# Kernel optimization log

Hardware: AMD Instinct MI355X
Metric: run time of the kernel (lower is better)

## Reference

```python
import math
import jax
import jax.numpy as jnp
from jax import lax
import numpy as np

D_MODEL = 1024
BATCH = 2
SEQ = 8192
DEPTH = 4

CTX_LEN = 256
GRID_W = 64
NORM_EPS = 1e-6
MIX_WIDTH = D_MODEL // 2

S5_WIDTH = MIX_WIDTH
S5_GROUP = 16
S5_GROUPS = S5_WIDTH // S5_GROUP
S5_STATE = 64

MLSTM_HEADS = 4
MLSTM_DV = MIX_WIDTH // MLSTM_HEADS
MLSTM_DK = MLSTM_DV // 2
MLSTM_QK = MLSTM_HEADS * MLSTM_DK
MLSTM_WIDTH = MLSTM_HEADS * MLSTM_DV
MLSTM_CHUNK = 128
MLSTM_COLS = 2 * MLSTM_QK + 2 * MLSTM_WIDTH + 4 * MLSTM_HEADS
M_INIT = -1e30

RWKV_N = 64
RWKV_WIDTH = MIX_WIDTH
RWKV_HEADS = RWKV_WIDTH // RWKV_N
RWKV_LORA_W = 64
RWKV_LORA_A = 64
RWKV_LORA_G = 128
RWKV_COLS = 3 * RWKV_WIDTH + RWKV_LORA_W + RWKV_LORA_A + RWKV_LORA_G
RWKV_GN_EPS = 64e-5

N_BRANCH = 3
D_IN = S5_WIDTH + MLSTM_COLS + RWKV_COLS + N_BRANCH * D_MODEL
MLP_HIDDEN = 4 * D_MODEL


def _split(z, sizes):
    cuts = [int(v) for v in np.cumsum(sizes)[:-1]]
    return jnp.split(z, cuts, axis=-1)


def _rmsnorm(x, g):
    xf = x.astype(jnp.float32)
    y = xf * lax.rsqrt(jnp.mean(xf * xf, axis=-1, keepdims=True) + NORM_EPS)
    return (y * g.astype(jnp.float32)).astype(x.dtype)


def _modulate(h, shift, scale):
    return h * (1.0 + scale) + shift


def _depthwise_conv3x3(z, w, b, rows, cols):
    n, l, ch = z.shape
    img = z.reshape(n, rows, cols, ch)
    out = lax.conv_general_dilated(img, w[:, :, None, :].astype(img.dtype), window_strides=(1, 1),
                                   padding='SAME', dimension_numbers=('NHWC', 'HWIO', 'NHWC'),
                                   feature_group_count=ch)
    return out.reshape(n, l, ch) + b


def _token_shift(z, mu_prev, mu_next):
    prev = jnp.pad(z[:, :-1], ((0, 0), (1, 0), (0, 0)))
    nxt = jnp.pad(z[:, 1:], ((0, 0), (0, 1), (0, 0)))
    return z + mu_prev * (prev - z) + mu_next * (nxt - z)


def _s5_discretise(a_re, a_im, log_dt, b_re, b_im):
    f32 = jnp.float32
    lam_re = jnp.minimum(a_re.astype(f32), -1e-4)
    lam_im = a_im.astype(f32)
    dt = jnp.exp(log_dt.astype(f32))[:, None]
    mag = jnp.exp(lam_re * dt)
    ar = mag * jnp.cos(lam_im * dt)
    ai = mag * jnp.sin(lam_im * dt)
    den = lam_re * lam_re + lam_im * lam_im
    nr = ar - 1.0
    cr = (nr * lam_re + ai * lam_im) / den
    ci = (ai * lam_re - nr * lam_im) / den
    b_re = b_re.astype(f32)
    b_im = b_im.astype(f32)
    br = cr[..., None] * b_re - ci[..., None] * b_im
    bi = cr[..., None] * b_im + ci[..., None] * b_re
    return ar, ai, br, bi


def _complex_affine_combine(e1, e2):
    ar1, ai1, br1, bi1 = e1
    ar2, ai2, br2, bi2 = e2
    return (ar2 * ar1 - ai2 * ai1, ar2 * ai1 + ai2 * ar1,
            ar2 * br1 - ai2 * bi1 + br2, ar2 * bi1 + ai2 * br1 + bi2)


def _s5_scan(u, ar, ai, br, bi, h0, reverse):
    n, l, _ = u.shape
    ug = u.reshape(n, l, S5_GROUPS, S5_GROUP)
    bur = jnp.einsum('blgc,gpc->blgp', ug, br)
    bui = jnp.einsum('blgc,gpc->blgp', ug, bi)
    if h0 is not None:
        hr0, hi0 = h0
        first = l - 1 if reverse else 0
        bur = bur.at[:, first].add(ar * hr0 - ai * hi0)
        bui = bui.at[:, first].add(ar * hi0 + ai * hr0)
    a_r = jnp.broadcast_to(ar, (1, l) + ar.shape)
    a_i = jnp.broadcast_to(ai, (1, l) + ai.shape)
    _, _, hr, hi = lax.associative_scan(_complex_affine_combine, (a_r, a_i, bur, bui),
                                        reverse=reverse, axis=1)
    return hr, hi


def _s5_readout(hr, hi, cr, ci):
    n, l = hr.shape[:2]
    y = jnp.einsum('blgp,gcp->blgc', hr, cr) - jnp.einsum('blgp,gcp->blgc', hi, ci)
    return y.reshape(n, l, S5_WIDTH)


def _s5_branch(uc, ul, a_re, a_im, log_dt, b_re, b_im, c_re, c_im, d_skip, w_glu, b_glu):
    f32 = jnp.float32
    uc = uc.astype(f32)
    ul = ul.astype(f32)
    d_skip = d_skip.astype(f32)
    yc = uc * d_skip
    yl = ul * d_skip
    for direction in range(2):
        reverse = direction == 1
        ar, ai, br, bi = _s5_discretise(a_re[direction], a_im[direction], log_dt[direction],
                                        b_re[direction], b_im[direction])
        cr = c_re[direction].astype(f32)
        ci = c_im[direction].astype(f32)
        hr, hi = _s5_scan(uc, ar, ai, br, bi, None, reverse)
        end = 0 if reverse else -1
        yc = yc + _s5_readout(hr, hi, cr, ci)
        hr, hi = _s5_scan(ul, ar, ai, br, bi, (hr[:, end], hi[:, end]), reverse)
        yl = yl + _s5_readout(hr, hi, cr, ci)

    def glu(y):
        z = jax.nn.gelu(y)
        return z * jax.nn.sigmoid(z @ w_glu + b_glu)

    return glu(yc), glu(yl)


def _mlstm_chunkwise(q, k, v, i_pre, f_pre, state0):
    n, h, l, dk = q.shape
    dv = v.shape[-1]
    cs = MLSTM_CHUNK
    nc = l // cs
    q = q.reshape(n, h, nc, cs, dk) * (dk ** -0.5)
    k = k.reshape(n, h, nc, cs, dk)
    v = v.reshape(n, h, nc, cs, dv)
    ig = i_pre.reshape(n, h, nc, cs)
    g = jnp.cumsum(jax.nn.log_sigmoid(f_pre).reshape(n, h, nc, cs), axis=-1)
    g_last = g[..., -1]
    a = g_last[..., None] - g + ig
    a_max = jnp.max(a, axis=-1)
    wgt = jnp.exp(a - a_max[..., None])
    c_loc = jnp.einsum('nhcs,nhcsv,nhcsk->nhcvk', wgt, v, k)
    n_loc = jnp.einsum('nhcs,nhcsk->nhck', wgt, k)

    def step(carry, inp):
        c_m, n_m, m = carry
        cl, nl, am, gl = inp
        m_new = jnp.maximum(gl + m, am)
        s_old = jnp.exp(gl + m - m_new)
        s_loc = jnp.exp(am - m_new)
        new = (s_old[..., None, None] * c_m + s_loc[..., None, None] * cl,
               s_old[..., None] * n_m + s_loc[..., None] * nl, m_new)
        return new, carry

    xs = (jnp.moveaxis(c_loc, 2, 0), jnp.moveaxis(n_loc, 2, 0),
          jnp.moveaxis(a_max, 2, 0), jnp.moveaxis(g_last, 2, 0))
    state_end, (c_in, n_in, m_in) = lax.scan(step, state0, xs)
    c_in = jnp.moveaxis(c_in, 0, 2)
    n_in = jnp.moveaxis(n_in, 0, 2)
    m_in = jnp.moveaxis(m_in, 0, 2)

    log_inter = g + m_in[..., None]
    log_intra = g[..., :, None] - g[..., None, :] + ig[..., None, :]
    order_mask = jnp.tril(jnp.ones((cs, cs), dtype=bool))
    log_intra = jnp.where(order_mask, log_intra, -jnp.inf)
    m_t = jnp.maximum(log_inter, jnp.max(log_intra, axis=-1))
    dmat = jnp.exp(log_intra - m_t[..., None])
    w_inter = jnp.exp(log_inter - m_t)
    s = jnp.einsum('nhctk,nhcsk->nhcts', q, k) * dmat
    num = (jnp.einsum('nhcts,nhcsv->nhctv', s, v)
           + w_inter[..., None] * jnp.einsum('nhctk,nhcvk->nhctv', q, c_in))
    den = jnp.sum(s, axis=-1) + w_inter * jnp.einsum('nhctk,nhck->nhct', q, n_in)
    hid = num / jnp.maximum(jnp.abs(den), jnp.exp(-m_t))[..., None]
    return hid.reshape(n, h, l, dv), state_end


def _mlstm_heads(t, d):
    n, l, _ = t.shape
    return t.reshape(n, l, -1, d).transpose(0, 2, 1, 3)


def _mlstm_features(z, conv_w, conv_b, gate_b, rows, cols):
    z = z.astype(jnp.float32)
    n, l, _ = z.shape
    qk_cols, v_cols, o_cols, g_cols = _split(z, (2 * MLSTM_QK, MLSTM_WIDTH, MLSTM_WIDTH, 4 * MLSTM_HEADS))
    qk = jax.nn.silu(_depthwise_conv3x3(qk_cols, conv_w, conv_b, rows, cols))
    q = _mlstm_heads(qk[..., :MLSTM_QK], MLSTM_DK)
    k = _mlstm_heads(qk[..., MLSTM_QK:], MLSTM_DK)
    v = _mlstm_heads(v_cols, MLSTM_DV)
    gates = (g_cols + gate_b).reshape(n, l, 4, MLSTM_HEADS).transpose(2, 0, 3, 1)

    def two_dir(fwd, bwd):
        return jnp.concatenate([fwd, jnp.flip(bwd, axis=2)], axis=0)

    return (two_dir(q, q), two_dir(k, k), two_dir(v, v),
            two_dir(gates[0], gates[1]), two_dir(gates[2], gates[3]), o_cols)


def _mlstm_branch(zc, zl, rows, conv_w, conv_b, gate_b, norm_g):
    f32 = jnp.float32
    n = zl.shape[0]
    qc, kc, vc, ic, fc, oc = _mlstm_features(zc, conv_w, conv_b, gate_b, 1, zc.shape[1])
    ql, kl, vl, il, fl, ol = _mlstm_features(zl, conv_w, conv_b, gate_b, rows, GRID_W)
    state0 = (jnp.zeros((2 * n, MLSTM_HEADS, MLSTM_DV, MLSTM_DK), f32),
              jnp.zeros((2 * n, MLSTM_HEADS, MLSTM_DK), f32),
              jnp.full((2 * n, MLSTM_HEADS), M_INIT, f32))
    hc, state_ctx = _mlstm_chunkwise(qc, kc, vc, ic, fc, state0)
    hl, _ = _mlstm_chunkwise(ql, kl, vl, il, fl, state_ctx)

    def readout(h2, o):
        hid = h2[:n] + jnp.flip(h2[n:], axis=2)
        hid = hid * lax.rsqrt(jnp.mean(hid * hid, axis=-1, keepdims=True) + NORM_EPS)
        b_, hh, l, dv = hid.shape
        hid = hid.transpose(0, 2, 1, 3).reshape(b_, l, hh * dv) * norm_g
        return hid * jax.nn.sigmoid(o)

    return readout(hc, oc), readout(hl, ol)


def _rwkv_heads(t):
    n, l, _ = t.shape
    return t.reshape(n, l, RWKV_HEADS, RWKV_N).transpose(1, 0, 2, 3)


def _rwkv_features(z, mu_prev, mu_next, w0, w_up, a0, a_up, g_up, k_k, k_a, r_k):
    z = _token_shift(z.astype(jnp.float32), mu_prev, mu_next)
    r, k, v, w_lo, a_lo, g_lo = _split(z, (RWKV_WIDTH,) * 3 + (RWKV_LORA_W, RWKV_LORA_A, RWKV_LORA_G))
    gate = jax.nn.sigmoid(g_lo) @ g_up
    kk = _rwkv_heads(k * k_k)
    kk = kk / jnp.maximum(jnp.sqrt(jnp.sum(kk * kk, axis=-1, keepdims=True)), 1e-12)
    w_lo = jnp.tanh(w_lo)
    decays, iclrs, keys = [], [], []
    for d in range(2):
        w_log = -jax.nn.softplus(-(w0[d] + w_lo @ w_up[d])) - 0.5
        decays.append(_rwkv_heads(jnp.exp(-jnp.exp(w_log))))
        a = jax.nn.sigmoid(a0[d] + a_lo @ a_up[d])
        iclrs.append(_rwkv_heads(a))
        keys.append(_rwkv_heads(k * (1.0 + (a - 1.0) * k_a)))
    r_h = _rwkv_heads(r)
    v_h = _rwkv_heads(v)
    bonus = jnp.sum(r_h * (keys[0] + keys[1]) * r_k, axis=-1, keepdims=True) * v_h
# ... rest of the reference not shown
```

## Files before the change

### kernel.hip

```cpp
#include <hip/hip_runtime.h>
#include <hip/hip_cooperative_groups.h>
#include <cstdio>
namespace cg = cooperative_groups;

#define LAS __attribute__((address_space(3)))
typedef unsigned short bf16_t;
typedef short bf16x8 __attribute__((ext_vector_type(8)));
typedef float f32x4 __attribute__((ext_vector_type(4)));
typedef unsigned u32x4 __attribute__((ext_vector_type(4)));
typedef unsigned u32x2 __attribute__((ext_vector_type(2)));

constexpr int T_TOK = 16896, SEQA = 8448, NCTX = 256;
constexpr int NLAYER = 4;
constexpr int LDS_BYTES = 143360;
constexpr size_t OFF_X = 0;
constexpr size_t OFF_H = 69206016;
constexpr size_t OFF_Z = 103809024;
constexpr size_t OFF_ZRW = OFF_Z + 69206016;
constexpr size_t OFF_MLG = 242221056;
constexpr size_t OFF_W = 243302400;
constexpr size_t OFF_YA = 281837568;
constexpr size_t OFF_YB = 299139072;
constexpr size_t OFF_YC = 316440576;
constexpr size_t OFF_F1 = 333742080;
constexpr size_t OFF_MOD = 402948096;
constexpr size_t OFF_S5P = 403243008;
constexpr size_t OFF_MLS = OFF_S5P + 4 * 589824;
constexpr size_t OFF_R2 = OFF_MLS + 16384;
constexpr size_t OFF_BAR = OFF_R2 + 34603008;
constexpr size_t WS_END = OFF_BAR + 16384;
constexpr size_t OFF_CLOC = OFF_F1;
constexpr size_t OFF_S5ST = OFF_F1 + 34873344;
constexpr size_t OFF_QKC = OFF_F1 + 43524096;
constexpr size_t OFF_ZG = OFF_R2;
constexpr size_t OFF_LORAIN = OFF_R2 + 17301504;
constexpr size_t W_MIX = 0, W_GATE = 8388608, W_GLU = 14680064, W_LORA = 15204352, W_PA = 16515072, W_PB = 17563648, W_PC = 18612224, W_OUT = 19660800, W_1 = 21757952, W_2 = 30146560;

struct Params {
    const float* in[42];
    float* out;
    unsigned char* ws;
};

typedef const __attribute__((address_space(4))) Params CParams;
__device__ __forceinline__ CParams& KPL() {
    unsigned long long a = (unsigned long long)__builtin_amdgcn_kernarg_segment_ptr();
    asm volatile("" : "+s"(a));
    return *(CParams*)a;
}
struct Ctx { int tid, bid, nb; };
__device__ __forceinline__ Ctx mkctx() { Ctx c; c.tid = threadIdx.x; c.bid = blockIdx.x; c.nb = gridDim.x; asm volatile("" : "+v"(c.tid), "+s"(c.bid), "+s"(c.nb)); return c; }
__device__ __forceinline__ float bf2f(unsigned v) { return __uint_as_float(v << 16); }
__device__ __forceinline__ float bflo(unsigned w) { return __uint_as_float(w << 16); }
__device__ __forceinline__ float bfhi(unsigned w) { return __uint_as_float(w & 0xffff0000u); }
__device__ __forceinline__ bf16_t f2bf(float f) { unsigned u = __float_as_uint(f); u += 0x7FFFu + ((u >> 16) & 1u); return (bf16_t)(u >> 16); }
__device__ __forceinline__ unsigned pk2(float lo, float hi) { return (unsigned)f2bf(lo) | ((unsigned)f2bf(hi) << 16); }
__device__ __forceinline__ void store4bf(bf16_t* p, f32x4 v) { u32x2 r; r.x = pk2(v[0], v[1]); r.y = pk2(v[2], v[3]); *(u32x2*)p = r; }
__device__ __forceinline__ float sigmoidf_(float x) { return 1.f / (1.f + __expf(-x)); }

#define DPP_F(x, ctrl, rmask) __int_as_float(__builtin_amdgcn_update_dpp(0, __float_as_int(x), ctrl, rmask, 0xF, false))
__device__ __forceinline__ float row8_sum(float x) {
    x += DPP_F(x, 0xB1, 0xF); x += DPP_F(x, 0x4E, 0xF); x += DPP_F(x, 0x141, 0xF); return x;
}
__device__ __forceinline__ float row16_sum(float x) {
    x += DPP_F(x, 0xB1, 0xF); x += DPP_F(x, 0x4E, 0xF); x += DPP_F(x, 0x141, 0xF); x += DPP_F(x, 0x140, 0xF); return x;
}
__device__ __forceinline__ float wave_sum(float x) {
// ... 132 lines not shown
            }
    }
};
}

template <class F>
__device__ __forceinline__ void run_gemm(const Ctx& cx, LAS unsigned char* lds, const bf16_t* A, const bf16_t* Bt, int N, int K, const F& f, int skip = 0) {
    pg8::Gemm g; g.A = A; g.Bt = Bt; g.M = T_TOK; g.N = N; g.K = K;
    pg8::StaticOrder S; S.init(T_TOK, N, cx.nb, cx.bid, skip);
    pg8::EpiT<F> E{f};
    pg8::gemm_phase(cx.tid, lds, g, S, E);
}

template <class E>
__device__ __forceinline__ void run_gemm_epi(const Ctx& cx, LAS unsigned char* lds, const bf16_t* A, const bf16_t* Bt, int N, int K, const E& e) {
    pg8::Gemm g; g.A = A; g.Bt = Bt; g.M = T_TOK; g.N = N; g.K = K;
    pg8::StaticOrder S; S.init(T_TOK, N, cx.nb, cx.bid);
    pg8::gemm_phase(cx.tid, lds, g, S, e);
}
__device__ __forceinline__ int row_vec(int row) { const int b = row >= SEQA ? 1 : 0; const int t = row - b * SEQA; return t < NCTX ? 2 : b; }

struct FInproj { bf16_t* za; float* mlg; bf16_t* zrw;
    __device__ __forceinline__ void operator()(int row, int col, f32x4 v) const {
        if (col < 2048) store4bf(za + (size_t)row * 2048 + col, v);
        else if (col < 2064) *(f32x4*)(mlg + (size_t)row * 16 + (col - 2048)) = v;
        else if (col < 3856) store4bf(zrw + (size_t)row * 1792 + (col - 2064), v);
    } };
struct FGlu { const bf16_t* zg; const float* bglu; bf16_t* ya;
    __device__ __forceinline__ void operator()(int row, int col, f32x4 v) const {
        const u32x2 z = *(const u32x2*)(zg + (size_t)row * 512 + col); const f32x4 b = *(const f32x4*)(bglu + col);
        f32x4 o; o[0] = bflo(z.x) * sigmoidf_(v[0] + b[0]); o[1] = bfhi(z.x) * sigmoidf_(v[1] + b[1]); o[2] = bflo(z.y) * sigmoidf_(v[2] + b[2]); o[3] = bfhi(z.y) * sigmoidf_(v[3] + b[3]);
        store4bf(ya + (size_t)row * 512 + col, o);
    } };
struct EpiLora { const float* w0; const float* a0; bf16_t* f2; bf16_t* grw;
    __device__ __forceinline__ void operator()(const f32x4 (&acc)[2][2][4][2], const pg8::Unit& u, int wr, int wc, int fr, int fq) const {
        const int row0 = u.pm * 256 + wr * 64 + fr, col0 = u.pn * 256 + wc * 32 + 4 * fq;
        const int pn = __builtin_amdgcn_readfirstlane(u.pn);
        if (pn < 8) {
            const float* bias = pn < 4 ? w0 : a0 - 1024;
#pragma unroll
            for (int bj = 0; bj < 2; ++bj)
#pragma unroll
                for (int n = 0; n < 2; ++n) {
                    const int col = col0 + bj * 128 + n * 16;
                    const f32x4 b = *(const f32x4*)(bias + col);
#pragma unroll
                    for (int ai = 0; ai < 2; ++ai)
#pragma unroll
                        for (int m = 0; m < 4; ++m) {
                            const int row = row0 + ai * 128 + m * 16; f32x4 o;
#pragma unroll
                            for (int e = 0; e < 4; ++e) { const float s = sigmoidf_(acc[ai][bj][m][n][e] + b[e]); o[e] = pn < 4 ? 1.f - __expf(-0.60653065971f * s) : s; }
                            store4bf(f2 + (size_t)row * 2048 + col, o);
                        }
                }
        } else {
#pragma unroll
            for (int ai = 0; ai < 2; ++ai)
#pragma unroll
                for (int m = 0; m < 4; ++m) { const int row = row0 + ai * 128 + m * 16;
#pragma unroll
                    for (int bj = 0; bj < 2; ++bj)
#pragma unroll
                        for (int n = 0; n < 2; ++n) store4bf(grw + (size_t)row * 512 + (col0 + bj * 128 + n * 16 - 2048), acc[ai][bj][m][n]); }
        }
    } };
struct FGate { bf16_t* g;
    __device__ __forceinline__ void operator()(int row, int col, f32x4 v) const {
        f32x4 o; o[0] = sigmoidf_(v[0]); o[1] = sigmoidf_(v[1]); o[2] = sigmoidf_(v[2]); o[3] = sigmoidf_(v[3]);
        store4bf(g + (size_t)row * 3072 + col, o);
    } };
template <int J> struct FMerge { const bf16_t* g; float* y32; bf16_t* ybf;
    __device__ __forceinline__ void operator()(int row, int col, f32x4 v) const {
        const u32x2 z = *(const u32x2*)(g + (size_t)row * 3072 + J * 1024 + col);
        f32x4 o; o[0] = bflo(z.x) * v[0]; o[1] = bfhi(z.x) * v[1]; o[2] = bflo(z.y) * v[2]; o[3] = bfhi(z.y) * v[3];
        float* yp = y32 + (size_t)row * 1024 + col;
        if (J == 0) *(f32x4*)yp = o;
        else if (J == 1) { f32x4 t = *(f32x4*)yp; *(f32x4*)yp = t + o; }
        else { f32x4 t = *(f32x4*)yp; store4bf(ybf + (size_t)row * 1024 + col, t + o); }
    } };
struct FResid { float* x; const float* modl; int chunk;
    __device__ __forceinline__ void operator()(int row, int col, f32x4 v) const {
        const f32x4 mg = *(const f32x4*)(modl + row_vec(row) * 6144 + chunk * 1024 + col);
        float* xp = x + (size_t)row * 1024 + col; f32x4 t = *(f32x4*)xp; *(f32x4*)xp = t + mg * v;
    } };
struct FMlp1 { bf16_t* hid;
// ... 246 lines not shown
        for (int jj = 0; jj < 16; ++jj) {
            const int tt = DIR ? 15 - jj : jj; const int tok = sc * 16 + tt;
            float bur = 0.f, bui = 0.f;
#pragma unroll
            for (int q = 0; q < 8; ++q) { const unsigned w = (unsigned)__builtin_amdgcn_readlane((int)ur[q], tok); const float x0 = bflo(w), x1 = bfhi(w);
                bur += br[2 * q] * x0 + br[2 * q + 1] * x1; bui += bi[2 * q] * x0 + bi[2 * q + 1] * x1; }
            const float nr = ar * hr - ai * hi + bur, ni = ar * hi + ai * hr + bui; hr = nr; hi = ni;
            hst[tt * 68 + lane] = hr; hst[1088 + tt * 68 + lane] = hi;
        }
        f32x4 a = (f32x4){0.f, 0.f, 0.f, 0.f};
        if (DIR) a = ybuf[sc * 64 + lane];
#pragma unroll
        for (int i = 0; i < 16; ++i) {
            const float xr = hst[(lane & 15) * 68 + 4 * i + (lane >> 4)], xi = hst[1088 + (lane & 15) * 68 + 4 * i + (lane >> 4)];
            a = __builtin_amdgcn_mfma_f32_16x16x4f32(xr, cbr[i], a, 0, 0, 0);
            a = __builtin_amdgcn_mfma_f32_16x16x4f32(xi, cbi[i], a, 0, 0, 0);
        }
        if (!DIR) ybuf[sc * 64 + lane] = a;
        else {
#pragma unroll
            for (int j = 0; j < 4; ++j) {
                const int row = row0 + sc * 16 + (lane >> 4) * 4 + j;
                const float u = bf2f(ZA[(size_t)row * 2048 + ch]);
                const float y = u * dsk + a[j];
                const float z = 0.5f * y * (1.f + tanhf(0.7978845608028654f * (y + 0.044715f * y * y * y)));
                ZG[(size_t)row * 512 + ch] = f2bf(z);
            }
        }
    }
}

__device__ __forceinline__ void phase_s5_final(int l, float* smf) {
    CParams& p = KPL(); const Ctx cx = mkctx();
    const int lane = cx.tid & 63, wid = cx.tid >> 6, gw = cx.bid * 8 + wid, nw = cx.nb * 8;
    const bf16_t* ZA = (const bf16_t*)(p.ws + OFF_Z);
    bf16_t* ZG = (bf16_t*)(p.ws + OFF_ZG);
    float* hst = smf + wid * 3200;
    f32x4* ybuf = (f32x4*)(hst + 2176);
    for (int item0 = gw; item0 < 8448; item0 += nw) {
        const int item = __builtin_amdgcn_readfirstlane(item0);
        const int chunk = item % 132, g = (item / 132) & 31, b = item / 4224;
        const int row0 = b * SEQA + chunk * 64;
        const u32x4 u0 = *(const u32x4*)(ZA + (size_t)(row0 + lane) * 2048 + g * 16), u1 = *(const u32x4*)(ZA + (size_t)(row0 + lane) * 2048 + g * 16 + 8);
        const unsigned ur[8] = {u0.x, u0.y, u0.z, u0.w, u1.x, u1.y, u1.z, u1.w};
        const float dsk = p.in[16][l * 512 + g * 16 + (lane & 15)];
        s5_final_dir<0>(p, l, b, g, chunk, lane, ur, hst, ybuf, row0, dsk, ZG);
        s5_final_dir<1>(p, l, b, g, chunk, lane, ur, hst, ybuf, row0, dsk, ZG);
    }
}

__device__ __forceinline__ int ml_row0(int b, int nc) { return b * SEQA + nc * 128; }
__device__ __forceinline__ int ml_order(int dir, int i) { return dir == 0 ? i : (i < 2 ? 1 - i : 67 - i); }

__device__ __forceinline__ void phase_ml_conv(int l) {
    CParams& p = KPL(); const Ctx cx = mkctx();
    const bf16_t* ZA = (const bf16_t*)(p.ws + OFF_Z);
    bf16_t* QKC = (bf16_t*)(p.ws + OFF_QKC);
    const float* cw = p.in[19] + (size_t)l * 9 * 512; const float* cb = p.in[20] + l * 512;
    for (int idx = cx.bid * 512 + cx.tid; idx < T_TOK * 64; idx += cx.nb * 512) {
        const int row = idx >> 6, c8 = (idx & 63) * 8;
        const int b = row >= SEQA ? 1 : 0, t = row - b * SEQA;
        const bool isctx = t < NCTX;
        const int tt = isctx ? t : t - NCTX, W = isctx ? 256 : 64, Hh = isctx ? 1 : 128;
        const int y = tt / W, x = tt % W;
        const int segrow0 = row - tt;
        float acc[8];
#pragma unroll
// ... 273 lines not shown
            u32x4 o; o.x = pk2(zs[0], zs[1]); o.y = pk2(zs[2], zs[3]); o.z = pk2(zs[4], zs[5]); o.w = pk2(zs[6], zs[7]);
            *(u32x4*)(F1 + (size_t)row * 2048 + q * 512 + lane * 8) = o;
            if (q == 1) {
                float kr[8], ssq = 0.f;
#pragma unroll
                for (int e = 0; e < 8; ++e) { kr[e] = zs[e] * kk_w[lane * 8 + e]; ssq += kr[e] * kr[e]; }
                ssq = row8_sum(ssq);
                const float inv = 1.f / fmaxf(sqrtf(ssq), 1e-12f);
                u32x4 o2; o2.x = pk2(kr[0] * inv, kr[1] * inv); o2.y = pk2(kr[2] * inv, kr[3] * inv); o2.z = pk2(kr[4] * inv, kr[5] * inv); o2.w = pk2(kr[6] * inv, kr[7] * inv);
                *(u32x4*)(F1 + (size_t)row * 2048 + 1536 + lane * 8) = o2;
            }
        }
        {
            const int col = 1536 + lane * 4;
            const u32x2 c2 = *(const u32x2*)(zc + col);
            u32x2 p2 = (u32x2){0u, 0u}, n2 = (u32x2){0u, 0u};
            if (hasp) p2 = *(const u32x2*)(zc - 1792 + col);
            if (hasn) n2 = *(const u32x2*)(zc + 1792 + col);
            const unsigned cc[2] = {c2.x, c2.y}, pp[2] = {p2.x, p2.y}, nn[2] = {n2.x, n2.y};
            float zs[4];
#pragma unroll
            for (int e = 0; e < 4; ++e) { const float z = (e & 1) ? bfhi(cc[e >> 1]) : bflo(cc[e >> 1]); const float pv = (e & 1) ? bfhi(pp[e >> 1]) : bflo(pp[e >> 1]); const float nx = (e & 1) ? bfhi(nn[e >> 1]) : bflo(nn[e >> 1]);
                const float s = z + mup[col + e] * (pv - z) + mun[col + e] * (nx - z);
                zs[e] = lane < 16 ? tanhf(s) : (lane < 32 ? s : sigmoidf_(s)); }
            u32x2 o; o.x = pk2(zs[0], zs[1]); o.y = pk2(zs[2], zs[3]);
            *(u32x2*)(LIN + (size_t)row * 256 + lane * 4) = o;
        }
    }
}

__device__ __forceinline__ int rw_tok(int dir, int i) { return dir == 0 ? i : (i < NCTX ? NCTX - 1 - i : 8703 - i); }

typedef float f32x2 __attribute__((ext_vector_type(2)));
constexpr int RW_REC = 352;
__device__ __forceinline__ void rw_load(const bf16_t* f1, const bf16_t* f2, int dir, int rg, int c, int pw, int lane, bf16_t (&in)[8][5], bf16_t (&vin)[8]) {
#pragma unroll
    for (int q = 0; q < 8; ++q) { const size_t t = (size_t)rw_tok(dir, c * 32 + pw * 8 + q);
        in[q][0] = f1[t * 2048 + lane]; in[q][1] = f1[t * 2048 + 512 + lane]; in[q][2] = f1[t * 2048 + 1536 + lane]; in[q][3] = f2[t * 2048 + lane]; in[q][4] = f2[t * 2048 + 1024 + lane];
        vin[q] = f1[t * 2048 + 1024 + rg * 8 + (lane & 7)]; }
}
__device__ __forceinline__ void rw_emit(const bf16_t (&in)[8][5], const bf16_t (&vin)[8], int pw, int lane, float ka, float* buf) {
#pragma unroll
    for (int q = 0; q < 8; ++q) {
        const float r = bf2f(in[q][0]), k = bf2f(in[q][1]), kk = bf2f(in[q][2]), u = bf2f(in[q][3]), a = bf2f(in[q][4]);
        const float w = 1.f - u, key = k * (1.f + (a - 1.f) * ka), kka = kk * a, wr = w * r;
        const float c1 = wave_sum(kka * r), c2 = wave_sum(key * r);
        float* rec = buf + (pw * 8 + q) * RW_REC;
        rec[lane] = kk; rec[64 + lane] = wr; rec[128 + lane] = w; rec[192 + lane] = kka; rec[256 + lane] = key;
        if (lane < 8) { f32x4 vc; vc[0] = bf2f(vin[q]); vc[1] = c1; vc[2] = c2; vc[3] = 0.f; *(f32x4*)(rec + 320 + lane * 4) = vc; }
    }
}

__device__ __forceinline__ void phase_rw_scan(int l, unsigned char* sm) {
    CParams& p = KPL(); const Ctx cx = mkctx();
    const int tid = cx.tid, lane = tid & 63, wid = __builtin_amdgcn_readfirstlane(tid >> 6);
    const bf16_t* F1 = (const bf16_t*)(p.ws + OFF_F1); const bf16_t* F2 = (const bf16_t*)(p.ws + OFF_Z);
    bf16_t* YRAW = (bf16_t*)(p.ws + OFF_R2);
    float* ring = (float*)sm;
    const bool is_scan = wid < 2, is_prod = (wid & 2) != 0;
    const int pw = (wid & 1) + ((wid >> 2) << 1);
    for (int item = cx.bid; item < 256; item += cx.nb) {
        const int chain = item >> 3, rg = item & 7; const int dir = chain >> 4, b = (chain >> 3) & 1, h = chain & 7;
        const float ka = p.in[31][l * 512 + h * 64 + lane];
        const bf16_t* f1 = F1 + (size_t)b * SEQA * 2048 + h * 64; const bf16_t* f2 = F2 + (size_t)b * SEQA * 2048 + dir * 512 + h * 64;
        const int row = rg * 8 + (wid & 1) * 4 + (lane >> 4);
        bf16_t* yr = YRAW + ((size_t)dir * T_TOK + (size_t)b * SEQA) * 512 + h * 64 + row;
        bf16_t pin[8][5], pvin[8];
        __syncthreads();
        if (is_prod) { rw_load(f1, f2, dir, rg, 0, pw, lane, pin, pvin); rw_emit(pin, pvin, pw, lane, ka, ring); rw_load(f1, f2, dir, rg, 1, pw, lane, pin, pvin); }
        __syncthreads();
        f32x2 S01 = (f32x2){0.f, 0.f}, S23 = (f32x2){0.f, 0.f};
        if (is_scan) __builtin_amdgcn_s_setprio(3);
#pragma unroll 1
        for (int c = 0; c < 264; ++c) {
            float* buf = ring + (c & 1) * (32 * RW_REC);
            if (is_prod) { if (c + 1 < 264) { rw_emit(pin, pvin, pw, lane, ka, ring + ((c + 1) & 1) * (32 * RW_REC)); rw_load(f1, f2, dir, rg, c + 2 < 264 ? c + 2 : c + 1, pw, lane, pin, pvin); } }
            else if (is_scan) {
                const float* rb = buf + (lane & 15) * 4;
                const float* vb = buf + 320 + ((wid & 1) * 4 + (lane >> 4)) * 4;
#pragma unroll 1
                for (int hf = 0; hf < 2; ++hf) {
                    const float* rh = rb + hf * 16 * RW_REC; const float* vh = vb + hf * 16 * RW_REC;
                    f32x4 kk4 = *(const f32x4*)(rh), wr4 = *(const f32x4*)(rh + 64), w4 = *(const f32x4*)(rh + 128), ka4 = *(const f32x4*)(rh + 192), ky4 = *(const f32x4*)(rh + 256), vc4 = *(const f32x4*)(vh);
                    f32x4 nkk = *(const f32x4*)(rh + RW_REC), nwr = *(const f32x4*)(rh + RW_REC + 64), nw = *(const f32x4*)(rh + RW_REC + 128), nka = *(const f32x4*)(rh + RW_REC + 192), nky = *(const f32x4*)(rh + RW_REC + 256), nvc = *(const f32x4*)(vh + RW_REC);
                    float ybuf = 0.f;
#pragma unroll
                    for (int j = 0; j < 16; ++j) {
                        f32x4 mkk, mwr, mw, mka, mky, mvc;
                        if (j < 14) { const int o = (j + 2) * RW_REC;
                            mkk = *(const f32x4*)(rh + o); mwr = *(const f32x4*)(rh + o + 64); mw = *(const f32x4*)(rh + o + 128); mka = *(const f32x4*)(rh + o + 192); mky = *(const f32x4*)(rh + o + 256); mvc = *(const f32x4*)(vh + o); }
                        const float vv = vc4[0];
                        f32x2 p1 = S01 * (f32x2){kk4[0], kk4[1]}; p1 = S23 * (f32x2){kk4[2], kk4[3]} + p1;
                        f32x2 p2 = S01 * (f32x2){wr4[0], wr4[1]}; p2 = S23 * (f32x2){wr4[2], wr4[3]} + p2;
                        const f32x2 vv2 = (f32x2){vv, vv};
                        f32x2 u01 = (f32x2){ky4[0], ky4[1]} * vv2; u01 = S01 * (f32x2){w4[0], w4[1]} + u01;
                        f32x2 u23 = (f32x2){ky4[2], ky4[3]} * vv2; u23 = S23 * (f32x2){w4[2], w4[3]} + u23;
                        const float sk = row16_sum(p1[0] + p1[1]);
                        const float q2 = row16_sum(p2[0] + p2[1]);
                        const f32x2 nsk2 = (f32x2){-sk, -sk};
                        S01 = (f32x2){ka4[0], ka4[1]} * nsk2 + u01; S23 = (f32x2){ka4[2], ka4[3]} * nsk2 + u23;
                        const float y = q2 - sk * vc4[1] + vv * vc4[2];
                        if ((lane & 15) == j) ybuf = y;
                        kk4 = nkk; wr4 = nwr; w4 = nw; ka4 = nka; ky4 = nky; vc4 = nvc;
                        if (j < 14) { nkk = mkk; nwr = mwr; nw = mw; nka = mka; nky = mky; nvc = mvc; }
                        __builtin_amdgcn_sched_barrier(0);
                    }
                    yr[(size_t)rw_tok(dir, c * 32 + hf * 16 + (lane & 15)) * 512] = f2bf(ybuf);
                }
            }
            asm volatile("s_waitcnt lgkmcnt(0)" ::: "memory"); __builtin_amdgcn_s_barrier(); asm volatile("" ::: "memory");
        }
        if (is_scan) __builtin_amdgcn_s_setprio(0);
// ... 113 lines not shown
            if (og + 1u == (tg + 1u) * nx) xb_add(&bar[XB_TOPGEN], 1u);
            else XB_SPIN(xb_ld(&bar[XB_TOPGEN]) == tg, bar);
            __builtin_amdgcn_fence(__ATOMIC_ACQUIRE, "agent");
            xb_add(&bar[XB_XGEN(x)], 1u);
            asm volatile("s_waitcnt vmcnt(0)" ::: "memory");
        } else {
            XB_SPIN(xb_ld(&bar[XB_XGEN(x)]) == gen, bar);
            __builtin_amdgcn_fence(__ATOMIC_ACQUIRE, "agent");
            asm volatile("s_waitcnt vmcnt(0)" ::: "memory");
        }
    }
    __syncthreads();
}

#ifndef PHM
#define PHM 0xFFFFFFFFull
#endif
#ifndef PHR
#define PHR 0ull
#endif
#ifndef SYNCREP
#define SYNCREP 1
#endif
template <int WHICH>
__device__ __forceinline__ void gemm_stage(int l, LAS unsigned char* lds) {
    CParams& p = KPL(); const Ctx cx = mkctx();
    const int sk = (l == NLAYER - 1) ? 1 : 0;
    unsigned char* ws = p.ws;
    float* X = (float*)(ws + OFF_X); bf16_t* H = (bf16_t*)(ws + OFF_H); bf16_t* ZA = (bf16_t*)(ws + OFF_Z); bf16_t* ZRW = (bf16_t*)(ws + OFF_ZRW);
    bf16_t* W = (bf16_t*)(ws + OFF_W);
    const float* MODL = (const float*)(ws + OFF_MOD) + (size_t)l * 3 * 6144;
    if constexpr (WHICH == 0) run_gemm(cx, lds, H, W + W_MIX / 2, 4096, 1024, FInproj{ZA, (float*)(ws + OFF_MLG), ZRW});
    else if constexpr (WHICH == 1) run_gemm(cx, lds, (const bf16_t*)(ws + OFF_ZG), W + W_GLU / 2, 512, 512, FGlu{(const bf16_t*)(ws + OFF_ZG), p.in[18] + l * 512, (bf16_t*)(ws + OFF_YA)});
    else if constexpr (WHICH == 2) run_gemm_epi(cx, lds, (const bf16_t*)(ws + OFF_LORAIN), W + W_LORA / 2, 2560, 256, EpiLora{p.in[25] + l * 1024, p.in[27] + l * 1024, ZA, ZRW});
    else if constexpr (WHICH == 3) run_gemm(cx, lds, H, W + W_GATE / 2, 3072, 1024, FGate{ZA}, sk);
    else if constexpr (WHICH == 4) run_gemm(cx, lds, (const bf16_t*)(ws + OFF_YA), W + W_PA / 2, 1024, 512, FMerge<0>{ZA, (float*)(ws + OFF_F1), H}, sk);
    else if constexpr (WHICH == 5) run_gemm(cx, lds, (const bf16_t*)(ws + OFF_YB), W + W_PB / 2, 1024, 512, FMerge<1>{ZA, (float*)(ws + OFF_F1), H}, sk);
    else if constexpr (WHICH == 6) run_gemm(cx, lds, (const bf16_t*)(ws + OFF_YC), W + W_PC / 2, 1024, 512, FMerge<2>{ZA, (float*)(ws + OFF_F1), H}, sk);
    else if constexpr (WHICH == 7) run_gemm(cx, lds, H, W + W_OUT / 2, 1024, 1024, FResid{X, MODL, 2}, sk);
    else if constexpr (WHICH == 8) run_gemm(cx, lds, H, W + W_1 / 2, 4096, 1024, FMlp1{ZA}, sk);
    else run_gemm(cx, lds, ZA, W + W_2 / 2, 1024, 4096, FResid{X, MODL, 5}, sk);
}

template <int l>
__device__ __forceinline__ void run_layer(cg::grid_group& grid, LAS unsigned char* lds, float* smf, unsigned char* smem) {
        if constexpr (l == 0) phase_wconv<0>(l, smf); else phase_wconv<1>(l, smf);
        __syncthreads();
        if constexpr ((PHM >> 2) & 1) { phase_norm(l, 0, l == 0); if constexpr ((PHR >> 2) & 1) { __syncthreads(); phase_norm(l, 0, l == 0); } }
        for (int sr = 0; sr < SYNCREP; ++sr) xsync(smem);
        if constexpr ((PHM >> 3) & 1) { gemm_stage<0>(l, lds); if constexpr ((PHR >> 3) & 1) { __syncthreads(); gemm_stage<0>(l, lds); } }
        for (int sr = 0; sr < SYNCREP; ++sr) xsync(smem);
        if constexpr ((PHM >> 4) & 1) { phase_s5_local(l); if constexpr ((PHR >> 4) & 1) { __syncthreads(); phase_s5_local(l); } }
        if constexpr ((PHM >> 5) & 1) { phase_ml_conv(l); if constexpr ((PHR >> 5) & 1) { __syncthreads(); phase_ml_conv(l); } }
        for (int sr = 0; sr < SYNCREP; ++sr) xsync(smem);
        if constexpr ((PHM >> 6) & 1) { phase_s5_carry(l); if constexpr ((PHR >> 6) & 1) { __syncthreads(); phase_s5_carry(l); } }
        if constexpr ((PHM >> 7) & 1) { phase_ml_local(l, smem); if constexpr ((PHR >> 7) & 1) { __syncthreads(); phase_ml_local(l, smem); } }
        for (int sr = 0; sr < SYNCREP; ++sr) xsync(smem);
        if constexpr ((PHM >> 8) & 1) { phase_s5_final(l, smf); if constexpr ((PHR >> 8) & 1) { __syncthreads(); phase_s5_final(l, smf); } }
        if constexpr ((PHM >> 9) & 1) { phase_ml_carry(); if constexpr ((PHR >> 9) & 1) { __syncthreads(); phase_ml_carry(); } }
        for (int sr = 0; sr < SYNCREP; ++sr) xsync(smem);
        if constexpr ((PHM >> 10) & 1) { gemm_stage<1>(l, lds); if constexpr ((PHR >> 10) & 1) { __syncthreads(); gemm_stage<1>(l, lds); } }
        if constexpr ((PHM >> 11) & 1) { phase_ml_out(l, smem); if constexpr ((PHR >> 11) & 1) { __syncthreads(); phase_ml_out(l, smem); } }
        for (int sr = 0; sr < SYNCREP; ++sr) xsync(smem);
        if constexpr ((PHM >> 12) & 1) { phase_rw_feat(l); if constexpr ((PHR >> 12) & 1) { __syncthreads(); phase_rw_feat(l); } }
        for (int sr = 0; sr < SYNCREP; ++sr) xsync(smem);
        if constexpr ((PHM >> 13) & 1) { gemm_stage<2>(l, lds); if constexpr ((PHR >> 13) & 1) { __syncthreads(); gemm_stage<2>(l, lds); } }
        for (int sr = 0; sr < SYNCREP; ++sr) xsync(smem);
        if constexpr ((PHM >> 14) & 1) { phase_rw_scan(l, smem); if constexpr ((PHR >> 14) & 1) { __syncthreads(); phase_rw_scan(l, smem); } }
        for (int sr = 0; sr < SYNCREP; ++sr) xsync(smem);
        if constexpr ((PHM >> 15) & 1) { phase_rw_out(l); if constexpr ((PHR >> 15) & 1) { __syncthreads(); phase_rw_out(l); } }
        for (int sr = 0; sr < SYNCREP; ++sr) xsync(smem);
        if constexpr ((PHM >> 17) & 1) { gemm_stage<3>(l, lds); if constexpr ((PHR >> 17) & 1) { __syncthreads(); gemm_stage<3>(l, lds); } }
        for (int sr = 0; sr < SYNCREP; ++sr) xsync(smem);
        if constexpr ((PHM >> 18) & 1) { gemm_stage<4>(l, lds); if constexpr ((PHR >> 18) & 1) { __syncthreads(); gemm_stage<4>(l, lds); } }
        if constexpr ((PHM >> 19) & 1) { gemm_stage<5>(l, lds); if constexpr ((PHR >> 19) & 1) { __syncthreads(); gemm_stage<5>(l, lds); } }
        if constexpr ((PHM >> 20) & 1) { gemm_stage<6>(l, lds); if constexpr ((PHR >> 20) & 1) { __syncthreads(); gemm_stage<6>(l, lds); } }
        for (int sr = 0; sr < SYNCREP; ++sr) xsync(smem);
        if constexpr ((PHM >> 21) & 1) { gemm_stage<7>(l, lds); if constexpr ((PHR >> 21) & 1) { __syncthreads(); gemm_stage<7>(l, lds); } }
        for (int sr = 0; sr < SYNCREP; ++sr) xsync(smem);
        if constexpr ((PHM >> 22) & 1) { phase_norm(l, 1, false); if constexpr ((PHR >> 22) & 1) { __syncthreads(); phase_norm(l, 1, false); } }
        for (int sr = 0; sr < SYNCREP; ++sr) xsync(smem);
        if constexpr ((PHM >> 23) & 1) { gemm_stage<8>(l, lds); if constexpr ((PHR >> 23) & 1) { __syncthreads(); gemm_stage<8>(l, lds); } }
        for (int sr = 0; sr < SYNCREP; ++sr) xsync(smem);
        gemm_stage<9>(l, lds);
        if constexpr (l < NLAYER - 1) { __syncthreads(); phase_wconv<2>(l + 1, smf); }
        for (int sr = 0; sr < SYNCREP; ++sr) xsync(smem);
    }

__global__ void __launch_bounds__(512, 2) fwd_megakernel(Params p_unused) {
    extern __shared__ __attribute__((aligned(16))) unsigned char smem[];
    cg::grid_group grid = cg::this_grid();
    LAS unsigned char* lds = (LAS unsigned char*)smem;
    float* smf = (float*)smem;

    xb_post(smem);
    phase_mod(smf); phase_s5_params();
    grid.sync();
    run_layer<0>(grid, lds, smf, smem);
    run_layer<1>(grid, lds, smf, smem);
    run_layer<2>(grid, lds, smf, smem);
    run_layer<3>(grid, lds, smf, smem);
    phase_final();
// ... 23 lines not shown
```

Baseline: 10.10 ms.

## Run RWKV scan concurrently with S5 final pass on split block halves

Moves the S5 final phase so it runs in the same barrier interval as the RWKV scan: the first half of the blocks run the RWKV scan and the second half run the S5 final pass. The RWKV scan is regrouped to 4 row groups of 16 with 4 scan and 4 producer waves per block, and the record size grows to hold 16 value entries. To avoid a buffer conflict, the LoRA epilogue now writes the first decay columns to a separate U0 buffer. ZG and S5 state get new workspace offsets, and the GLU GEMM stage moves after the scan. The aim is to hide the serial, latency-bound RWKV scan behind S5 work and cut one grid-wide sync, at the cost of fewer blocks per phase and more workspace.

```diff
diff --git a/kernel.hip b/kernel.hip
--- a/kernel.hip
+++ b/kernel.hip
@@ -28,11 +28,12 @@
 constexpr size_t OFF_MLS = OFF_S5P + 4 * 589824;
 constexpr size_t OFF_R2 = OFF_MLS + 16384;
 constexpr size_t OFF_BAR = OFF_R2 + 34603008;
-constexpr size_t WS_END = OFF_BAR + 16384;
+constexpr size_t OFF_S5ST = OFF_BAR + 16384;
+constexpr size_t WS_END = OFF_S5ST + 8650752;
 constexpr size_t OFF_CLOC = OFF_F1;
-constexpr size_t OFF_S5ST = OFF_F1 + 34873344;
+constexpr size_t OFF_U0 = OFF_ZRW + 17301504;
 constexpr size_t OFF_QKC = OFF_F1 + 43524096;
-constexpr size_t OFF_ZG = OFF_R2;
+constexpr size_t OFF_ZG = OFF_ZRW + 34603008;
 constexpr size_t OFF_LORAIN = OFF_R2 + 17301504;
 constexpr size_t W_MIX = 0, W_GATE = 8388608, W_GLU = 14680064, W_LORA = 15204352, W_PA = 16515072, W_PB = 17563648, W_PC = 18612224, W_OUT = 19660800, W_1 = 21757952, W_2 = 30146560;
 
@@ -231,7 +232,7 @@
         f32x4 o; o[0] = bflo(z.x) * sigmoidf_(v[0] + b[0]); o[1] = bfhi(z.x) * sigmoidf_(v[1] + b[1]); o[2] = bflo(z.y) * sigmoidf_(v[2] + b[2]); o[3] = bfhi(z.y) * sigmoidf_(v[3] + b[3]);
         store4bf(ya + (size_t)row * 512 + col, o);
     } };
-struct EpiLora { const float* w0; const float* a0; bf16_t* f2; bf16_t* grw;
+struct EpiLora { const float* w0; const float* a0; bf16_t* f2; bf16_t* grw; bf16_t* u0;
     __device__ __forceinline__ void operator()(const f32x4 (&acc)[2][2][4][2], const pg8::Unit& u, int wr, int wc, int fr, int fq) const {
         const int row0 = u.pm * 256 + wr * 64 + fr, col0 = u.pn * 256 + wc * 32 + 4 * fq;
         const int pn = __builtin_amdgcn_readfirstlane(u.pn);
@@ -250,7 +251,7 @@
                             const int row = row0 + ai * 128 + m * 16; f32x4 o;
 #pragma unroll
                             for (int e = 0; e < 4; ++e) { const float s = sigmoidf_(acc[ai][bj][m][n][e] + b[e]); o[e] = pn < 4 ? 1.f - __expf(-0.60653065971f * s) : s; }
-                            store4bf(f2 + (size_t)row * 2048 + col, o);
+                            if (pn < 2) store4bf(u0 + (size_t)row * 512 + col, o); else store4bf(f2 + (size_t)row * 2048 + col, o);
                         }
                 }
         } else {
@@ -563,7 +564,9 @@
 
 __device__ __forceinline__ void phase_s5_final(int l, float* smf) {
     CParams& p = KPL(); const Ctx cx = mkctx();
-    const int lane = cx.tid & 63, wid = cx.tid >> 6, gw = cx.bid * 8 + wid, nw = cx.nb * 8;
+    const int nscan = cx.nb >= 2 ? cx.nb / 2 : 0;
+    if (cx.bid < nscan) return;
+    const int lane = cx.tid & 63, wid = cx.tid >> 6, gw = (cx.bid - nscan) * 8 + wid, nw = (cx.nb - nscan) * 8;
     const bf16_t* ZA = (const bf16_t*)(p.ws + OFF_Z);
     bf16_t* ZG = (bf16_t*)(p.ws + OFF_ZG);
     float* hst = smf + wid * 3200;
@@ -903,12 +906,12 @@
 __device__ __forceinline__ int rw_tok(int dir, int i) { return dir == 0 ? i : (i < NCTX ? NCTX - 1 - i : 8703 - i); }
 
 typedef float f32x2 __attribute__((ext_vector_type(2)));
-constexpr int RW_REC = 352;
-__device__ __forceinline__ void rw_load(const bf16_t* f1, const bf16_t* f2, int dir, int rg, int c, int pw, int lane, bf16_t (&in)[8][5], bf16_t (&vin)[8]) {
+constexpr int RW_REC = 384;
+__device__ __forceinline__ void rw_load(const bf16_t* f1, const bf16_t* f2, const bf16_t* fu, int ustr, int dir, int rg, int c, int pw, int lane, bf16_t (&in)[8][5], bf16_t (&vin)[8]) {
 #pragma unroll
     for (int q = 0; q < 8; ++q) { const size_t t = (size_t)rw_tok(dir, c * 32 + pw * 8 + q);
-        in[q][0] = f1[t * 2048 + lane]; in[q][1] = f1[t * 2048 + 512 + lane]; in[q][2] = f1[t * 2048 + 1536 + lane]; in[q][3] = f2[t * 2048 + lane]; in[q][4] = f2[t * 2048 + 1024 + lane];
-        vin[q] = f1[t * 2048 + 1024 + rg * 8 + (lane & 7)]; }
+        in[q][0] = f1[t * 2048 + lane]; in[q][1] = f1[t * 2048 + 512 + lane]; in[q][2] = f1[t * 2048 + 1536 + lane]; in[q][3] = fu[t * ustr + lane]; in[q][4] = f2[t * 2048 + 1024 + lane];
+        vin[q] = f1[t * 2048 + 1024 + rg * 16 + (lane & 15)]; }
 }
 __device__ __forceinline__ void rw_emit(const bf16_t (&in)[8][5], const bf16_t (&vin)[8], int pw, int lane, float ka, float* buf) {
 #pragma unroll
@@ -918,7 +921,7 @@
         const float c1 = wave_sum(kka * r), c2 = wave_sum(key * r);
         float* rec = buf + (pw * 8 + q) * RW_REC;
         rec[lane] = kk; rec[64 + lane] = wr; rec[128 + lane] = w; rec[192 + lane] = kka; rec[256 + lane] = key;
-        if (lane < 8) { f32x4 vc; vc[0] = bf2f(vin[q]); vc[1] = c1; vc[2] = c2; vc[3] = 0.f; *(f32x4*)(rec + 320 + lane * 4) = vc; }
+        if (lane < 16) { f32x4 vc; vc[0] = bf2f(vin[q]); vc[1] = c1; vc[2] = c2; vc[3] = 0.f; *(f32x4*)(rec + 320 + lane * 4) = vc; }
     }
 }
 
@@ -928,27 +931,31 @@
     const bf16_t* F1 = (const bf16_t*)(p.ws + OFF_F1); const bf16_t* F2 = (const bf16_t*)(p.ws + OFF_Z);
     bf16_t* YRAW = (bf16_t*)(p.ws + OFF_R2);
     float* ring = (float*)sm;
-    const bool is_scan = wid < 2, is_prod = (wid & 2) != 0;
-    const int pw = (wid & 1) + ((wid >> 2) << 1);
-    for (int item = cx.bid; item < 256; item += cx.nb) {
-        const int chain = item >> 3, rg = item & 7; const int dir = chain >> 4, b = (chain >> 3) & 1, h = chain & 7;
+    const bool is_scan = wid < 4, is_prod = wid >= 4;
+    const int pw = wid & 3;
+    const int nscan = cx.nb >= 2 ? cx.nb / 2 : 1;
+    if (cx.bid >= nscan) return;
+    for (int item = cx.bid; item < 128; item += nscan) {
+        const int chain = item >> 2, rg = item & 3; const int dir = chain >> 4, b = (chain >> 3) & 1, h = chain & 7;
         const float ka = p.in[31][l * 512 + h * 64 + lane];
         const bf16_t* f1 = F1 + (size_t)b * SEQA * 2048 + h * 64; const bf16_t* f2 = F2 + (size_t)b * SEQA * 2048 + dir * 512 + h * 64;
-        const int row = rg * 8 + (wid & 1) * 4 + (lane >> 4);
+        const int ustr = dir ? 2048 : 512;
+        const bf16_t* fu = dir ? f2 : (const bf16_t*)(p.ws + OFF_U0) + (size_t)b * SEQA * 512 + h * 64;
+        const int row = rg * 16 + (wid & 3) * 4 + (lane >> 4);
         bf16_t* yr = YRAW + ((size_t)dir * T_TOK + (size_t)b * SEQA) * 512 + h * 64 + row;
         bf16_t pin[8][5], pvin[8];
         __syncthreads();
-        if (is_prod) { rw_load(f1, f2, dir, rg, 0, pw, lane, pin, pvin); rw_emit(pin, pvin, pw, lane, ka, ring); rw_load(f1, f2, dir, rg, 1, pw, lane, pin, pvin); }
+        if (is_prod) { rw_load(f1, f2, fu, ustr, dir, rg, 0, pw, lane, pin, pvin); rw_emit(pin, pvin, pw, lane, ka, ring); rw_load(f1, f2, fu, ustr, dir, rg, 1, pw, lane, pin, pvin); }
         __syncthreads();
         f32x2 S01 = (f32x2){0.f, 0.f}, S23 = (f32x2){0.f, 0.f};
         if (is_scan) __builtin_amdgcn_s_setprio(3);
 #pragma unroll 1
         for (int c = 0; c < 264; ++c) {
             float* buf = ring + (c & 1) * (32 * RW_REC);
-            if (is_prod) { if (c + 1 < 264) { rw_emit(pin, pvin, pw, lane, ka, ring + ((c + 1) & 1) * (32 * RW_REC)); rw_load(f1, f2, dir, rg, c + 2 < 264 ? c + 2 : c + 1, pw, lane, pin, pvin); } }
+            if (is_prod) { if (c + 1 < 264) { rw_emit(pin, pvin, pw, lane, ka, ring + ((c + 1) & 1) * (32 * RW_REC)); rw_load(f1, f2, fu, ustr, dir, rg, c + 2 < 264 ? c + 2 : c + 1, pw, lane, pin, pvin); } }
             else if (is_scan) {
                 const float* rb = buf + (lane & 15) * 4;
-                const float* vb = buf + 320 + ((wid & 1) * 4 + (lane >> 4)) * 4;
+                const float* vb = buf + 320 + ((wid & 3) * 4 + (lane >> 4)) * 4;
 #pragma unroll 1
                 for (int hf = 0; hf < 2; ++hf) {
                     const float* rh = rb + hf * 16 * RW_REC; const float* vh = vb + hf * 16 * RW_REC;
@@ -1128,7 +1135,7 @@
     const float* MODL = (const float*)(ws + OFF_MOD) + (size_t)l * 3 * 6144;
     if constexpr (WHICH == 0) run_gemm(cx, lds, H, W + W_MIX / 2, 4096, 1024, FInproj{ZA, (float*)(ws + OFF_MLG), ZRW});
     else if constexpr (WHICH == 1) run_gemm(cx, lds, (const bf16_t*)(ws + OFF_ZG), W + W_GLU / 2, 512, 512, FGlu{(const bf16_t*)(ws + OFF_ZG), p.in[18] + l * 512, (bf16_t*)(ws + OFF_YA)});
-    else if constexpr (WHICH == 2) run_gemm_epi(cx, lds, (const bf16_t*)(ws + OFF_LORAIN), W + W_LORA / 2, 2560, 256, EpiLora{p.in[25] + l * 1024, p.in[27] + l * 1024, ZA, ZRW});
+    else if constexpr (WHICH == 2) run_gemm_epi(cx, lds, (const bf16_t*)(ws + OFF_LORAIN), W + W_LORA / 2, 2560, 256, EpiLora{p.in[25] + l * 1024, p.in[27] + l * 1024, ZA, ZRW, (bf16_t*)(ws + OFF_U0)});
     else if constexpr (WHICH == 3) run_gemm(cx, lds, H, W + W_GATE / 2, 3072, 1024, FGate{ZA}, sk);
     else if constexpr (WHICH == 4) run_gemm(cx, lds, (const bf16_t*)(ws + OFF_YA), W + W_PA / 2, 1024, 512, FMerge<0>{ZA, (float*)(ws + OFF_F1), H}, sk);
     else if constexpr (WHICH == 5) run_gemm(cx, lds, (const bf16_t*)(ws + OFF_YB), W + W_PB / 2, 1024, 512, FMerge<1>{ZA, (float*)(ws + OFF_F1), H}, sk);
@@ -1152,18 +1159,18 @@
         if constexpr ((PHM >> 6) & 1) { phase_s5_carry(l); if constexpr ((PHR >> 6) & 1) { __syncthreads(); phase_s5_carry(l); } }
         if constexpr ((PHM >> 7) & 1) { phase_ml_local(l, smem); if constexpr ((PHR >> 7) & 1) { __syncthreads(); phase_ml_local(l, smem); } }
         for (int sr = 0; sr < SYNCREP; ++sr) xsync(smem);
-        if constexpr ((PHM >> 8) & 1) { phase_s5_final(l, smf); if constexpr ((PHR >> 8) & 1) { __syncthreads(); phase_s5_final(l, smf); } }
         if constexpr ((PHM >> 9) & 1) { phase_ml_carry(); if constexpr ((PHR >> 9) & 1) { __syncthreads(); phase_ml_carry(); } }
         for (int sr = 0; sr < SYNCREP; ++sr) xsync(smem);
-        if constexpr ((PHM >> 10) & 1) { gemm_stage<1>(l, lds); if constexpr ((PHR >> 10) & 1) { __syncthreads(); gemm_stage<1>(l, lds); } }
         if constexpr ((PHM >> 11) & 1) { phase_ml_out(l, smem); if constexpr ((PHR >> 11) & 1) { __syncthreads(); phase_ml_out(l, smem); } }
         for (int sr = 0; sr < SYNCREP; ++sr) xsync(smem);
         if constexpr ((PHM >> 12) & 1) { phase_rw_feat(l); if constexpr ((PHR >> 12) & 1) { __syncthreads(); phase_rw_feat(l); } }
         for (int sr = 0; sr < SYNCREP; ++sr) xsync(smem);
         if constexpr ((PHM >> 13) & 1) { gemm_stage<2>(l, lds); if constexpr ((PHR >> 13) & 1) { __syncthreads(); gemm_stage<2>(l, lds); } }
         for (int sr = 0; sr < SYNCREP; ++sr) xsync(smem);
-        if constexpr ((PHM >> 14) & 1) { phase_rw_scan(l, smem); if constexpr ((PHR >> 14) & 1) { __syncthreads(); phase_rw_scan(l, smem); } }
-        for (int sr = 0; sr < SYNCREP; ++sr) xsync(smem);
+        phase_rw_scan(l, smem);
+        phase_s5_final(l, smf);
+        for (int sr = 0; sr < SYNCREP; ++sr) xsync(smem);
+        gemm_stage<1>(l, lds);
         if constexpr ((PHM >> 15) & 1) { phase_rw_out(l); if constexpr ((PHR >> 15) & 1) { __syncthreads(); phase_rw_out(l); } }
         for (int sr = 0; sr < SYNCREP; ++sr) xsync(smem);
         if constexpr ((PHM >> 17) & 1) { gemm_stage<3>(l, lds); if constexpr ((PHR >> 17) & 1) { __syncthreads(); gemm_stage<3>(l, lds); } }
```

Result: faster. 9.006 ms (-10.9%).
